# Kernel optimization log

Measured on AMD Instinct MI355X. Metric: run time of the kernel, lower is better.

## Reference

```python
"""Hybrid decoder trunk: DEPTH layers of a Griffin-style parallel-branch hybrid block.

Per layer (pre-RMSNorm everywhere, plain residual adds):
  x <- x + 1/2 * SwiGLU_1(RMSNorm(x))                     (macaron half-step FFN, before mixing)
  u  = RMSNorm(x);  z = u @ W_in   (one combined projection, columns partitioned among all head groups)
  branch A: multi-head latent attention (low-rank q / kv latents, decoupled shared rotary key), causal
  branch B: HGRN2 gated linear recurrence with state expansion and layer-wise forget lower bound (chunkwise)
  branch C: cross-attention (4 heads) into the fixed memory tokens mem
  each branch -> its own D_MODEL-wide projection; merged = sum_b sigmoid(gate_b(u)) * y_b
  x <- x + merged @ W_out                                   (single shared output projection)
  x <- x + 1/2 * SwiGLU_2(RMSNorm(x))                     (macaron half-step FFN, after mixing)
Final RMSNorm.

Inputs: x (BATCH, SEQ, D_MODEL) f32, mem (BATCH, 256, D_MODEL) f32, positions (BATCH, SEQ) int32,
plus per-layer parameters stacked on a leading DEPTH axis.
Output: (BATCH, SEQ, D_MODEL).
"""
import jax, jax.numpy as jnp
from jax import lax
import numpy as np

D_MODEL = 1024
BATCH = 4
SEQ = 4096
DEPTH = 4

MEM_LEN = 256
MLA_HEADS = 8
MLA_NOPE = 64
MLA_ROPE = 32
MLA_V = 64
Q_LORA = 384
KV_LORA = 256
ROPE_THETA = 10000.0
Q_BLOCK = 128
HG_HEADS = 4
HG_KDIM = 128
HG_VDIM = 128
HG_CHUNK = 64
MEM_HEADS = 4
MEM_HDIM = 128
D_FF = 2816
N_BRANCH = 3
NORM_EPS = 1e-6

MLA_QK = MLA_NOPE + MLA_ROPE
HG_K = HG_HEADS * HG_KDIM
HG_V = HG_HEADS * HG_VDIM
MEM_W = MEM_HEADS * MEM_HDIM
IN_SPLITS = (Q_LORA, KV_LORA, MLA_ROPE, HG_K, HG_K, HG_V, HG_V, MEM_W, N_BRANCH * D_MODEL)
D_IN = sum(IN_SPLITS)


def rmsnorm(x, g):
    xf = x.astype(jnp.float32)
    y = xf * lax.rsqrt(jnp.mean(xf * xf, axis=-1, keepdims=True) + NORM_EPS)
    return (y * g.astype(jnp.float32)).astype(x.dtype)


def swiglu(x, w_in, w_out):
    a, b = jnp.split(x @ w_in, 2, axis=-1)
    return (jax.nn.silu(a) * b) @ w_out


def split_sizes(z, sizes):
    idx = [int(v) for v in np.cumsum(sizes)[:-1]]
    return jnp.split(z, idx, axis=-1)


def apply_rope(t, cos, sin):
    tf = t.astype(jnp.float32)
    t1, t2 = jnp.split(tf, 2, axis=-1)
    out = jnp.concatenate([t1 * cos - t2 * sin, t2 * cos + t1 * sin], axis=-1)
    return out.astype(t.dtype)


def causal_mla_attention(q_nope, q_rope, k_nope, k_rope, v):
    B, S, H, _ = q_nope.shape
    nb = S // Q_BLOCK
    scale = MLA_QK ** -0.5
    k_pos = jnp.arange(S)

    def to_blocks(t):
        return jnp.moveaxis(t.reshape((B, nb, Q_BLOCK) + t.shape[2:]), 1, 0)

    def block(args):
        i, qn, qr = args
        s = jnp.einsum('bqhd,bkhd->bhqk', qn, k_nope) + jnp.einsum('bqhd,bkd->bhqk', qr, k_rope)
        s = s.astype(jnp.float32) * scale
        q_pos = i * Q_BLOCK + jnp.arange(Q_BLOCK)
        s = jnp.where(q_pos[:, None] >= k_pos[None, :], s, -jnp.inf)
        p = jax.nn.softmax(s, axis=-1).astype(v.dtype)
        return jnp.einsum('bhqk,bkhd->bqhd', p, v)

    o = lax.map(block, (jnp.arange(nb), to_blocks(q_nope), to_blocks(q_rope)))
    return jnp.moveaxis(o, 0, 1).reshape(B, S, H * MLA_V)


def mla_branch(c_q, c_kv, k_r, cos, sin, q_norm_g, kv_norm_g, w_uq, w_uk, w_uv):
    B, S, _ = c_q.shape
    q = (rmsnorm(c_q, q_norm_g) @ w_uq).reshape(B, S, MLA_HEADS, MLA_QK)
    q_nope = q[..., :MLA_NOPE]
    q_rope = apply_rope(q[..., MLA_NOPE:], cos[:, :, None, :], sin[:, :, None, :])
    k_rope = apply_rope(k_r, cos, sin)
    ckv = rmsnorm(c_kv, kv_norm_g)
    k_nope = (ckv @ w_uk).reshape(B, S, MLA_HEADS, MLA_NOPE)
    v = (ckv @ w_uv).reshape(B, S, MLA_HEADS, MLA_V)
    return causal_mla_attention(q_nope, q_rope, k_nope, k_rope, v)


def chunk_gated_recurrence(q, k, v, g):
    """S_t = diag(exp(g_t)) S_{t-1} + k_t outer v_t ; o_t = S_t^T q_t, in chunks of HG_CHUNK.
    q,k,g (B,S,H,K) float32, v (B,S,H,V) float32 -> o (B,S,H,V)."""
    B, S, H, K = q.shape
    V = v.shape[-1]
    n = S // HG_CHUNK
    causal = jnp.tril(jnp.ones((HG_CHUNK, HG_CHUNK), dtype=bool))

    def chunks(t):
        return t.reshape(B, n, HG_CHUNK, H, t.shape[-1]).transpose(1, 0, 3, 2, 4)

    def step(state, inp):
        qc, kc, vc, gc = inp
        G = jnp.cumsum(gc, axis=2)
        o_inter = jnp.einsum('bhck,bhkv->bhcv', qc * jnp.exp(G), state)
        diff = G[:, :, :, None, :] - G[:, :, None, :, :]
        decay = jnp.exp(jnp.where(causal[:, :, None], diff, -jnp.inf))
        A = jnp.einsum('bhtsk,bhsk->bhts', qc[:, :, :, None, :] * decay, kc)
        o_intra = jnp.einsum('bhts,bhsv->bhtv', A, vc)
        G_last = G[:, :, -1:, :]
        new_state = jnp.exp(G_last[:, :, 0, :])[..., None] * state + jnp.einsum(
            'bhck,bhcv->bhkv', kc * jnp.exp(G_last - G), vc)
        return new_state, o_inter + o_intra

    s0 = jnp.zeros((B, H, K, V), jnp.float32)
    _, o = lax.scan(step, s0, (chunks(q), chunks(k), chunks(v), chunks(g)))
    return o.transpose(1, 0, 3, 2, 4).reshape(B, S, H, V)


def hgrn2_branch(q, f_logit, i_in, gate, lb, o_norm_g):
    B, S, _ = q.shape
    dt = q.dtype
    qf = jax.nn.silu(q.astype(jnp.float32)).reshape(B, S, HG_HEADS, HG_KDIM)
    z = f_logit.astype(jnp.float32)
    g = jnp.logaddexp(jnp.log(lb), jnp.log1p(-lb) + jax.nn.log_sigmoid(z))
    k = (1.0 - lb) * jax.nn.sigmoid(-z)
    g = g.reshape(B, S, HG_HEADS, HG_KDIM)
    k = k.reshape(B, S, HG_HEADS, HG_KDIM)
    v = i_in.astype(jnp.float32).reshape(B, S, HG_HEADS, HG_VDIM)
    o = chunk_gated_recurrence(qf, k, v, g)
    o = rmsnorm(o, o_norm_g) * jax.nn.silu(gate.astype(jnp.float32).reshape(B, S, HG_HEADS, HG_VDIM))
    return o.reshape(B, S, HG_V).astype(dt)


def memory_branch(q, mem_n, w_mem_kv):
    B, S, _ = q.shape
    M = mem_n.shape[1]
    qh = q.reshape(B, S, MEM_HEADS, MEM_HDIM)
    k, v = jnp.split(mem_n @ w_mem_kv, 2, axis=-1)
    k = k.reshape(B, M, MEM_HEADS, MEM_HDIM)
    v = v.reshape(B, M, MEM_HEADS, MEM_HDIM)
    s = jnp.einsum('bqhd,bmhd->bhqm', qh, k).astype(jnp.float32) * (MEM_HDIM ** -0.5)
    p = jax.nn.softmax(s, axis=-1).astype(v.dtype)
    return jnp.einsum('bhqm,bmhd->bqhd', p, v).reshape(B, S, MEM_W)


def setup_inputs(seed: int = 0) -> dict:
    key = jax.random.key(seed)
    ks = jax.random.split(key, 32)
    f32 = jnp.float32

    def w(k, shape, fan_in):
        return jax.random.normal(k, shape, f32) * (fan_in ** -0.5)

    def gain(k, shape):
        return 1.0 + 0.02 * jax.random.normal(k, shape, f32)

    x = jax.random.normal(ks[0], (BATCH, SEQ, D_MODEL), f32)
    mem = jax.random.normal(ks[1], (BATCH, MEM_LEN, D_MODEL), f32)
    offsets = jax.random.randint(ks[2], (BATCH, 1), 0, 1024, dtype=jnp.int32)
    positions = offsets + jnp.arange(SEQ, dtype=jnp.int32)[None, :]
    return {
        "x": x,
        "mem": mem,
        "positions": positions,
        "ffn1_norm": gain(ks[3], (DEPTH, D_MODEL)),
        "w_ffn1_in": w(ks[4], (DEPTH, D_MODEL, 2 * D_FF), D_MODEL),
        "w_ffn1_out": w(ks[5], (DEPTH, D_FF, D_MODEL), D_FF),
        "mix_norm": gain(ks[6], (DEPTH, D_MODEL)),
        "w_in": w(ks[7], (DEPTH, D_MODEL, D_IN), D_MODEL),
        "q_lat_norm": gain(ks[8], (DEPTH, Q_LORA)),
        "kv_lat_norm": gain(ks[9], (DEPTH, KV_LORA)),
        "w_uq": w(ks[10], (DEPTH, Q_LORA, MLA_HEADS * MLA_QK), Q_LORA),
        "w_uk": w(ks[11], (DEPTH, KV_LORA, MLA_HEADS * MLA_NOPE), KV_LORA),
        "w_uv": w(ks[12], (DEPTH, KV_LORA, MLA_HEADS * MLA_V), KV_LORA),
        "w_o_mla": w(ks[13], (DEPTH, MLA_HEADS * MLA_V, D_MODEL), MLA_HEADS * MLA_V),
        "hg_lower_bounds": jax.random.normal(ks[14], (DEPTH, HG_K), f32),
        "hg_out_norm": gain(ks[15], (DEPTH, HG_VDIM)),
        "w_o_hg": w(ks[16], (DEPTH, HG_V, D_MODEL), HG_V),
        "mem_norm": gain(ks[17], (DEPTH, D_MODEL)),
        "w_mem_kv": w(ks[18], (DEPTH, D_MODEL, 2 * MEM_W), D_MODEL),
        "w_o_mem": w(ks[19], (DEPTH, MEM_W, D_MODEL), MEM_W),
        "w_out": w(ks[20], (DEPTH, D_MODEL, D_MODEL), D_MODEL),
        "ffn2_norm": gain(ks[21], (DEPTH, D_MODEL)),
        "w_ffn2_in": w(ks[22], (DEPTH, D_MODEL, 2 * D_FF), D_MODEL),
        "w_ffn2_out": w(ks[23], (DEPTH, D_FF, D_MODEL), D_FF),
        "final_norm": gain(ks[24], (D_MODEL,)),
    }


def reference(x, mem, positions, ffn1_norm, w_ffn1_in, w_ffn1_out, mix_norm, w_in,
              q_lat_norm, kv_lat_norm, w_uq, w_uk, w_uv, w_o_mla, hg_lower_bounds,
              hg_out_norm, w_o_hg, mem_norm, w_mem_kv, w_o_mem, w_out, ffn2_norm,
              w_ffn2_in, w_ffn2_out, final_norm):
    B, S, D = x.shape
    inv_freq = ROPE_THETA ** (-jnp.arange(0, MLA_ROPE, 2, dtype=jnp.float32) / MLA_ROPE)
    ang = positions.astype(jnp.float32)[..., None] * inv_freq
    cos, sin = jnp.cos(ang), jnp.sin(ang)
    lbs = jnp.cumsum(jax.nn.softmax(hg_lower_bounds.astype(jnp.float32), axis=0), axis=0)
    lbs = lbs - lbs[0:1]

    for l in range(DEPTH):
        x = x + 0.5 * swiglu(rmsnorm(x, ffn1_norm[l]), w_ffn1_in[l], w_ffn1_out[l])
        u = rmsnorm(x, mix_norm[l])
        c_q, c_kv, k_r, hq, hf, hi, hgate, mq, gate_logits = split_sizes(u @ w_in[l], IN_SPLITS)
        y_mla = mla_branch(c_q, c_kv, k_r, cos, sin, q_lat_norm[l], kv_lat_norm[l],
                           w_uq[l], w_uk[l], w_uv[l]) @ w_o_mla[l]
        y_hg = hgrn2_branch(hq, hf, hi, hgate, lbs[l], hg_out_norm[l]) @ w_o_hg[l]
        mem_n = rmsnorm(mem, mem_norm[l])
        y_mem = memory_branch(mq, mem_n, w_mem_kv[l]) @ w_o_mem[l]
        gates = jax.nn.sigmoid(gate_logits.reshape(B, S, N_BRANCH, D))
        merged = gates[:, :, 0] * y_mla + gates[:, :, 1] * y_hg + gates[:, :, 2] * y_mem
        x = x + merged @ w_out[l]
        x = x + 0.5 * swiglu(rmsnorm(x, ffn2_norm[l]), w_ffn2_in[l], w_ffn2_out[l])

    return rmsnorm(x, final_norm)
```

## Files before the change

### kernel.hip

```cpp
#include <hip/hip_runtime.h>
#include <hip/hip_cooperative_groups.h>
#include <cstdio>
#include <cstdint>
namespace cg = cooperative_groups;
#define DI __device__ __forceinline__
namespace pg8 {
#define PG8_LAS __attribute__((address_space(3)))
typedef unsigned short bf16_t;
typedef short bf16x8 __attribute__((ext_vector_type(8)));
typedef float f32x4 __attribute__((ext_vector_type(4)));
typedef unsigned u32x4 __attribute__((ext_vector_type(4)));
constexpr int BM = 256, BK = 64, HALF = 128, HTB = HALF * BK * 2  , STAGE_BYTES = 8 * HTB, NXCD = 8, WGM = 8;

__host__ __device__ __forceinline__ int lds_byte(int r, int c) { const int st = (r >> 4) * 2 + (c >> 5), rr = r & 15, cc = c & 31, ob = rr * 64 + cc * 2; return st * 1024 + (ob ^ (((ob >> 9) & 1) << 5)); }
__host__ __device__ __forceinline__ void stage_rc(int b, int& R, int& C) { const int st = b / 1024, sb = b % 1024, swz = sb ^ (((sb >> 9) & 1) << 5); R = (st >> 1) * 16 + swz / 64; C = (st & 1) * 32 + (swz % 64) / 2; }
__host__ __device__ __forceinline__ int perm32(int rho) { const int n = rho >> 4, i = rho & 15; return 8 * (i >> 2) + 4 * n + (i & 3); }

struct Unit { int pm, pn; };
struct Gemm { const bf16_t* A; const bf16_t* Bt; int M, N, K; };

struct StaticOrder {
    int nM, nN, nwg, G, c;
    __host__ __device__ void init(int M, int N, int G_, int c_) { nM = M / BM; nN = N / BM; nwg = nM * nN; G = G_; c = c_; }
    __host__ __device__ bool next(int i, Unit& u) const {
// ... 134 lines not shown
typedef float f32x2_t __attribute__((ext_vector_type(2)));
typedef __bf16 bf16x2_t __attribute__((ext_vector_type(2)));
typedef short bf16x8 __attribute__((ext_vector_type(8)));
typedef short s16x4 __attribute__((ext_vector_type(4)));
typedef unsigned u32x4 __attribute__((ext_vector_type(4)));
typedef unsigned u32x2 __attribute__((ext_vector_type(2)));

constexpr int T = 16384, D = 1024, SEQ = 4096, NBATCH = 4, DFF = 2816, DEPTH = 4, NIN = 6400, DIN = 6304;
constexpr int NTHREADS = 512, NWAVES = 8;
constexpr float EPS = 1e-6f;
constexpr float QSCALE_MLA = 0.14724498f;
constexpr float QSCALE_MEM = 0.12751743f;

constexpr size_t MiB = 1u << 20;
constexpr size_t WT_W1IN = 0;
constexpr size_t WT_W1OUT = WT_W1IN + (size_t)5632 * 1024 * 2;
constexpr size_t WT_WIN = WT_W1OUT + (size_t)1024 * 2816 * 2;
constexpr size_t WT_WUQ = WT_WIN + (size_t)NIN * 1024 * 2;
constexpr size_t WT_WUKV = WT_WUQ + (size_t)768 * 384 * 2;
constexpr size_t WT_WOMLA = WT_WUKV + (size_t)1024 * 256 * 2;
constexpr size_t WT_WOHG = WT_WOMLA + (size_t)1024 * 512 * 2;
constexpr size_t WT_WOMEM = WT_WOHG + (size_t)1024 * 512 * 2;
constexpr size_t WT_WMEMKV = WT_WOMEM + (size_t)1024 * 512 * 2;
constexpr size_t WT_WOUT = WT_WMEMKV + (size_t)1024 * 1024 * 2;
constexpr size_t WT_W2IN = WT_WOUT + (size_t)1024 * 1024 * 2;
constexpr size_t WT_W2OUT = WT_W2IN + (size_t)5632 * 1024 * 2;
constexpr size_t WT_END = WT_W2OUT + (size_t)1024 * 2816 * 2;
static_assert(WT_END <= 54 * MiB, "weights");
constexpr size_t WS_XB = 54 * MiB;
constexpr size_t WS_SSQ = WS_XB + 32 * MiB;
constexpr size_t WS_SSQQ = WS_SSQ + 1 * MiB;
constexpr size_t WS_SSQKV = WS_SSQQ + 1 * MiB;
constexpr size_t WS_COS = WS_SSQKV + 1 * MiB;
constexpr size_t WS_SIN = WS_COS + 1 * MiB;
constexpr size_t WS_LBS = WS_SIN + 1 * MiB;
constexpr size_t WS_MEMB = WS_LBS + 65536;
constexpr size_t WS_MEMRSTD = WS_MEMB + 2 * MiB;
constexpr size_t WS_MK = WS_MEMRSTD + 65536;
constexpr size_t WS_MVT = WS_MK + 1 * MiB;
constexpr size_t WS_DEC = WS_MVT + 1 * MiB;
constexpr size_t WS_MIX = WS_DEC + 1 * MiB;
constexpr size_t WS_CQ = WS_MIX;
constexpr size_t WS_CKV = WS_CQ + 12 * MiB;
constexpr size_t WS_KR = WS_CKV + 8 * MiB;
constexpr size_t WS_HQ = WS_KR + 1 * MiB;
constexpr size_t WS_GG = WS_HQ + 16 * MiB;
constexpr size_t WS_HK = WS_GG + 32 * MiB;
constexpr size_t WS_HV = WS_HK + 16 * MiB;
constexpr size_t WS_HGT = WS_HV + 16 * MiB;
constexpr size_t WS_MQ = WS_HGT + 16 * MiB;
constexpr size_t WS_GATES = WS_MQ + 16 * MiB;
constexpr size_t WS_Q = WS_GATES + 96 * MiB;
constexpr size_t WS_KC = WS_Q + 24 * MiB;
constexpr size_t WS_VT = WS_KC + 24 * MiB;
constexpr size_t WS_LT = WS_VT + 16 * MiB;
constexpr size_t WS_AO = WS_LT + 64 * MiB;
constexpr size_t WS_CTL = WS_AO + 16 * MiB;
constexpr size_t CTL_BYTES = 16384;
constexpr size_t WS_END = WS_CTL + 65536;
constexpr size_t WS_HO = WS_CQ;
constexpr size_t WS_MERGED = WS_GG;
constexpr size_t WS_MO = WS_Q;
constexpr size_t WS_H = WS_MIX;
// ... 91 lines not shown
#pragma unroll
            for (int m = 0; m < 4; ++m) {
                const int row = rowb + ai * 128 + m * 16;
                float ss = 0.f;
#pragma unroll
                for (int bj = 0; bj < 2; ++bj) {
                    const size_t off = (size_t)row * D + colb + 128 * bj;
                    const f32x4 x0 = xv[m][bj][0] + scale * acc[ai][bj][m][0], x1 = xv[m][bj][1] + scale * acc[ai][bj][m][1];
                    *(f32x4*)(X + off) = x0; *(f32x4*)(X + off + 4) = x1;
                    float o[8] = {x0.x, x0.y, x0.z, x0.w, x1.x, x1.y, x1.z, x1.w};
                    *(u32x4*)(XB + off) = pk8(o);
#pragma unroll
                    for (int e = 0; e < 8; ++e) ss += o[e] * o[e];
                }
                ss += __shfl_xor(ss, 16); ss += __shfl_xor(ss, 32);
                if (fq == 0) ssq[(size_t)row * 16 + u.pn * 4 + wc] = ss;
            }
        }
    }
};

struct EpiWin {
    static constexpr bool PERM = true, AFTER_DRAIN = false;
    const float* ssq; const float* lbs  ; const float* cosT; const float* sinT;
    bf16 *CQ, *CKV, *KC, *HQ, *HK, *HV, *HGT, *MQ, *GATES; float *GG, *SSQQ, *SSQKV;
    DI void operator()(EPI_ARGS) const {
        EPI_OPAQUE
        const int rowb = u.pm * 256 + wr * 64 + fr;
        float rs8[8]; rstd8(ssq, 16, 4, 1.0f / 1024.0f, 1.0f, rowb, fq, rs8);
#pragma unroll
        for (int ai = 0; ai < 2; ++ai)
#pragma unroll
            for (int m = 0; m < 4; ++m) {
                const int row = rowb + ai * 128 + m * 16;
                const float rs = rs8[ai * 4 + m];
#pragma unroll
                for (int bj = 0; bj < 2; ++bj) {
                    const int hh = 2 * u.pn + bj, cw = 32 * wc + 8 * fq;
                    float v[8];
#pragma unroll
                    for (int n = 0; n < 2; ++n)
#pragma unroll
                        for (int j = 0; j < 4; ++j) v[4 * n + j] = acc[ai][bj][m][n][j] * rs;
                    if (hh < 5) {
                        float ss = 0.f;
#pragma unroll
                        for (int e = 0; e < 8; ++e) ss += v[e] * v[e];
                        ss += __shfl_xor(ss, 16); ss += __shfl_xor(ss, 32);
                        if (hh < 3) { *(u32x4*)(CQ + (size_t)row * 384 + hh * 128 + cw) = pk8(v); if (fq == 0) SSQQ[(size_t)row * 16 + hh * 4 + wc] = ss; }
                        else { *(u32x4*)(CKV + (size_t)row * 256 + (hh - 3) * 128 + cw) = pk8(v); if (fq == 0) SSQKV[(size_t)row * 8 + (hh - 3) * 4 + wc] = ss; }
// ... 425 lines not shown
        for (int q4 = 0; q4 < 4; ++q4) { const f32x4 x = *(const LAS f32x4*)(Ost + t * 132 + part * 16 + q4 * 4); ov[4 * q4] = x.x; ov[4 * q4 + 1] = x.y; ov[4 * q4 + 2] = x.z; ov[4 * q4 + 3] = x.w; }
#pragma unroll
        for (int e = 0; e < 16; ++e) ss += ov[e] * ov[e];
        ss += __shfl_xor(ss, 1); ss += __shfl_xor(ss, 2); ss += __shfl_xor(ss, 4);
        const float rs = rsqrtf(ss * (1.0f / 128.0f) + EPS);
        const size_t off = (t0 + t) * 512 + hd * 128 + part * 16;
        float gt[16];
        unpk8(*(const u32x4*)(HGT + off), gt); unpk8(*(const u32x4*)(HGT + off + 8), gt + 8);
#pragma unroll
        for (int e = 0; e < 16; ++e) ov[e] = ov[e] * rs * onorm[part * 16 + e] * gt[e];
        *(u32x4*)(HO + off) = pk8(ov); *(u32x4*)(HO + off + 8) = pk8(ov + 8);
    }
    __syncthreads();
}

DI int dest_row(int mode, int n) {
    if (mode == 0) return n;
    if (mode == 1) { const int j = n < DFF ? n : n - DFF; return (j >> 7) * 256 + (n < DFF ? 0 : 128) + (j & 127); }
    if (mode == 2) { if (n < 640) return n; if (n < 672) { const int j = n - 640; return 640 + (j < 16 ? 2 * j : 2 * (j - 16) + 1); } if (n < 3232) return 768 + (n - 672); return 3328 + (n - 3232); }
    const int hd = n / 96, w = n - hd * 96; if (w < 64) return n; const int j = w - 64; return hd * 96 + 64 + (j < 16 ? 2 * j : 2 * (j - 16) + 1);
}
DI void conv_item(const float* W, int K, int N, bf16* WT, const float* gain, int mode, int row_off, LAS float* scr, int item, int lane) {
    const int nblk = N / 32, kb = item / nblk, nb = item - kb * nblk, k0 = 64 * kb, n0 = 32 * nb;
#pragma unroll 8
    for (int i = 0; i < 32; ++i) { const int kk = 2 * i + (lane >> 5); scr[kk * 33 + (lane & 31)] = W[(size_t)(k0 + kk) * N + n0 + (lane & 31)]; }
    asm volatile("s_waitcnt lgkmcnt(0)" ::: "memory");
    const int c = lane & 7;
    float gn[8];
#pragma unroll
    for (int e = 0; e < 8; ++e) gn[e] = gain ? gain[k0 + 8 * c + e] : 1.0f;
#pragma unroll
    for (int j = 0; j < 4; ++j) { const int n = (lane >> 3) + 8 * j; const LAS float* s = scr + (8 * c) * 33 + n;
        float v[8];
#pragma unroll
        for (int e = 0; e < 8; ++e) v[e] = s[e * 33] * gn[e];
        *(u32x4*)(WT + (size_t)(row_off + dest_row(mode, n0 + n)) * K + k0 + 8 * c) = pk8(v); }
    asm volatile("s_waitcnt lgkmcnt(0)" ::: "memory");
}

#define XB_TMO      128
#define XB_XCNT(j)  (256  + 64 * (j))
#define XB_XSUB(j)  (1280 + 64 * (j))
#define XB_XGEN(j)  (2304 + 64 * (j))
#define XB_TOP      3328
#define XB_TOPGEN   3392
#define XCD_BAR_WORDS 3456
#define XB_SPIN_CAP (1u << 18)
static_assert(XCD_BAR_WORDS * 4 <= CTL_BYTES, "barrier words inside the memset region");
// ... 32 lines not shown
            const unsigned og = xb_add(&bar[XB_TOP], 1u);
            const unsigned tg = og / nx;
            if (og + 1u == (tg + 1u) * nx) xb_add(&bar[XB_TOPGEN], 1u);
            else XB_SPIN(xb_ld(&bar[XB_TOPGEN]) == tg, bar);
            __builtin_amdgcn_fence(__ATOMIC_ACQUIRE, "agent");
            xb_add(&bar[XB_XGEN(b.x)], 1u);
            asm volatile("s_waitcnt vmcnt(0)" ::: "memory");
        } else {
            XB_SPIN(xb_ld(&bar[XB_XGEN(b.x)]) == gen, bar);
            __builtin_amdgcn_fence(__ATOMIC_ACQUIRE, "agent");
            asm volatile("s_waitcnt vmcnt(0)" ::: "memory");
        }
    }
    __syncthreads();
}

struct Args { const void* in[25]; float* out; unsigned char* ws; int ph_lo, ph_hi; };
typedef const __attribute__((address_space(4))) unsigned long long* ka_t;
DI unsigned long long KA(int i) { ka_t p = (ka_t)__builtin_amdgcn_kernarg_segment_ptr(); asm volatile("" : "+s"(p)); return p[i]; }
#define KIN(i) ((const float*)KA(i))
#define KOUT ((float*)KA(25))
#define KWS ((unsigned char*)KA(26))

DI void conv_layer(int l, LAS unsigned char* lds) {
    int tid_o = threadIdx.x; asm volatile("" : "+v"(tid_o)); const int tid = tid_o, wave = __builtin_amdgcn_readfirstlane(tid >> 6), lane = tid & 63;
    LAS float* scr = (LAS float*)(lds + wave * 16384);
    const int gw = blockIdx.x * NWAVES + wave, NGW = gridDim.x * NWAVES;
    unsigned char* ws = KWS;
    const float* f1n = KIN(3) + l * 1024; const float* w1i = KIN(4) + (size_t)l * 1024 * 5632; const float* w1o = KIN(5) + (size_t)l * 2816 * 1024;
    const float* mxn = KIN(6) + l * 1024; const float* win = KIN(7) + (size_t)l * 1024 * DIN;
    const float* qln = KIN(8) + l * 384; const float* kvn = KIN(9) + l * 256;
    const float* wuq = KIN(10) + (size_t)l * 384 * 768; const float* wuk = KIN(11) + (size_t)l * 256 * 512; const float* wuv = KIN(12) + (size_t)l * 256 * 512;
    const float* womla = KIN(13) + (size_t)l * 512 * 1024; const float* wohg = KIN(16) + (size_t)l * 512 * 1024;
    const float* memn = KIN(17) + l * 1024; const float* wmkv = KIN(18) + (size_t)l * 1024 * 1024; const float* womem = KIN(19) + (size_t)l * 512 * 1024;
    const float* wout = KIN(20) + (size_t)l * 1024 * 1024;
    const float* f2n = KIN(21) + l * 1024; const float* w2i = KIN(22) + (size_t)l * 1024 * 5632; const float* w2o = KIN(23) + (size_t)l * 2816 * 1024;
    constexpr int I_FI = 16 * 176, I_FO = 44 * 32, I_WIN = 16 * 197, I_UQ = 6 * 24, I_UK = 4 * 16, I_WO = 8 * 32, I_SQ = 16 * 32;
    constexpr int NITEMS = 2 * I_FI + 2 * I_FO + I_WIN + I_UQ + 2 * I_UK + 3 * I_WO + 2 * I_SQ;
    for (int it = gw; it < NITEMS; it += NGW) {
        int r = it;
        if (r < I_FI) { conv_item(w1i, 1024, 5632, (bf16*)(ws + WT_W1IN), f1n, 1, 0, scr, r, lane); continue; } r -= I_FI;
        if (r < I_FI) { conv_item(w2i, 1024, 5632, (bf16*)(ws + WT_W2IN), f2n, 1, 0, scr, r, lane); continue; } r -= I_FI;
        if (r < I_FO) { conv_item(w1o, 2816, 1024, (bf16*)(ws + WT_W1OUT), nullptr, 0, 0, scr, r, lane); continue; } r -= I_FO;
        if (r < I_FO) { conv_item(w2o, 2816, 1024, (bf16*)(ws + WT_W2OUT), nullptr, 0, 0, scr, r, lane); continue; } r -= I_FO;
        if (r < I_WIN) { conv_item(win, 1024, DIN, (bf16*)(ws + WT_WIN), mxn, 2, 0, scr, r, lane); continue; } r -= I_WIN;
        if (r < I_UQ) { conv_item(wuq, 384, 768, (bf16*)(ws + WT_WUQ), qln, 3, 0, scr, r, lane); continue; } r -= I_UQ;
        if (r < I_UK) { conv_item(wuk, 256, 512, (bf16*)(ws + WT_WUKV), kvn, 0, 0, scr, r, lane); continue; } r -= I_UK;
        if (r < I_UK) { conv_item(wuv, 256, 512, (bf16*)(ws + WT_WUKV), kvn, 0, 512, scr, r, lane); continue; } r -= I_UK;
        if (r < I_WO) { conv_item(womla, 512, 1024, (bf16*)(ws + WT_WOMLA), nullptr, 0, 0, scr, r, lane); continue; } r -= I_WO;
        if (r < I_WO) { conv_item(wohg, 512, 1024, (bf16*)(ws + WT_WOHG), nullptr, 0, 0, scr, r, lane); continue; } r -= I_WO;
        if (r < I_WO) { conv_item(womem, 512, 1024, (bf16*)(ws + WT_WOMEM), nullptr, 0, 0, scr, r, lane); continue; } r -= I_WO;
        if (r < I_SQ) { conv_item(wmkv, 1024, 1024, (bf16*)(ws + WT_WMEMKV), memn, 0, 0, scr, r, lane); continue; } r -= I_SQ;
        conv_item(wout, 1024, 1024, (bf16*)(ws + WT_WOUT), nullptr, 0, 0, scr, r, lane);
    }
    u32x4* pad = (u32x4*)(ws + WT_WIN + (size_t)672 * 1024 * 2);
    for (int i = blockIdx.x * NTHREADS + tid; i < 96 * 1024 * 2 / 16; i += gridDim.x * NTHREADS) pad[i] = (u32x4){0, 0, 0, 0};
}

DI void prep_phase() {
    int tid_o = threadIdx.x; asm volatile("" : "+v"(tid_o)); const int tid = tid_o, wave = __builtin_amdgcn_readfirstlane(tid >> 6), lane = tid & 63;
    const int gw = blockIdx.x * NWAVES + wave, NGW = gridDim.x * NWAVES;
    unsigned char* ws = KWS; float* xout = KOUT;
    const float* x = KIN(0); const float* mem = KIN(1); const int* pos = (const int*)KA(2);
    bf16* XB = (bf16*)(ws + WS_XB); float* SSQ = (float*)(ws + WS_SSQ);
    for (int m = gw; m < T; m += NGW) {
        const f32x4* xr = (const f32x4*)(x + (size_t)m * D) + lane; f32x4* orow = (f32x4*)(xout + (size_t)m * D) + lane; u32x2* xb = (u32x2*)(XB + (size_t)m * D) + lane;
        float s = 0.f;
#pragma unroll
        for (int j = 0; j < 4; ++j) { const f32x4 v = xr[64 * j]; orow[64 * j] = v; s += (v.x * v.x + v.y * v.y) + (v.z * v.z + v.w * v.w); u32x2 w; w.x = pk2(v.x, v.y); w.y = pk2(v.z, v.w); xb[64 * j] = w; }
        s = wave_sum(s);
        if (lane < 16) SSQ[(size_t)m * 16 + lane] = lane == 0 ? s : 0.f;
    }
    bf16* MEMB = (bf16*)(ws + WS_MEMB); float* MRS = (float*)(ws + WS_MEMRSTD);
    for (int m = gw; m < 1024; m += NGW) {
        const f32x4* xr = (const f32x4*)(mem + (size_t)m * D) + lane; u32x2* xb = (u32x2*)(MEMB + (size_t)m * D) + lane;
        float s = 0.f;
#pragma unroll
        for (int j = 0; j < 4; ++j) { const f32x4 v = xr[64 * j]; s += (v.x * v.x + v.y * v.y) + (v.z * v.z + v.w * v.w); u32x2 w; w.x = pk2(v.x, v.y); w.y = pk2(v.z, v.w); xb[64 * j] = w; }
        s = wave_sum(s);
// ... 15 lines not shown
        const float e0 = __expf(a0 - mx), e1 = __expf(a1 - mx), e2 = __expf(a2 - mx), e3 = __expf(a3 - mx), inv = 1.0f / (e0 + e1 + e2 + e3);
        LBS[i] = 0.f; LBS[512 + i] = e1 * inv; LBS[1024 + i] = (e1 + e2) * inv; LBS[1536 + i] = (e1 + e2 + e3) * inv;
    }
}

__global__ void __launch_bounds__(NTHREADS, 2) fwd_kernel(Args A_unused) {
    extern __shared__ __attribute__((aligned(16))) unsigned char lds_raw[];
    LAS unsigned char* lds = (LAS unsigned char*)lds_raw;
    cg::grid_group grid = cg::this_grid();
    int ph = 0;
    int lo, hi; { const unsigned long long w = KA(27); lo = (int)(unsigned)w; hi = (int)(unsigned)(w >> 32); }
#define RUN (ph >= lo && ph < hi)
    volatile LAS unsigned* bst = (volatile LAS unsigned*)(lds + 131072 + 512);
    if (threadIdx.x < 2) bst[threadIdx.x] = 0u;
    __syncthreads();
    if (threadIdx.x == 0) (void)xb_add(&((unsigned*)(KWS + WS_CTL))[XB_XCNT(xb_xcc_id())], 1u);
#define SEAM do { if (ph >= lo && ph + 1 < hi) { if (ph == 1) grid.sync(); else { XcdBarrier xb_; xb_.bar = (unsigned*)(KWS + WS_CTL); xb_.x = xb_xcc_id(); xb_.st = bst; xcd_barrier(xb_); } } ++ph; } while (0)
#define WSP(T_, name, off) T_* name = (T_*)(ws + (off))
#define REPEAT(n_) for (int rep_ = 0; rep_ < (n_); ++rep_, ((rep_ < (n_)) ? grid.sync() : (void)0))

    if (RUN) { prep_phase(); }
    ++ph;
    for (int l = 0; l < DEPTH; ++l) {
#ifndef SKIP_CONV
        if (RUN) REPEAT(REP_CONV) { conv_layer(l, lds); __syncthreads(); }
#endif
        SEAM;
#ifndef SKIP_G1
        if (RUN) REPEAT(REP_P1) { unsigned char* ws = KWS; EpiSwiglu E{(bf16*)(ws + WS_H), (const float*)(ws + WS_SSQ)}; run_gemm(lds, (const bf16*)(ws + WS_XB), (const bf16*)(ws + WT_W1IN), T, 5632, 1024, 0, E); }
#endif
        SEAM;
#ifndef SKIP_G2
        if (RUN) { unsigned char* ws = KWS; EpiResid E{KOUT, (bf16*)(ws + WS_XB), (float*)(ws + WS_SSQ), 0.5f}; run_gemm(lds, (const bf16*)(ws + WS_H), (const bf16*)(ws + WT_W1OUT), T, 1024, DFF, 0, E); }
#endif
        SEAM;
#ifndef SKIP_WIN
        if (RUN) REPEAT(REP_P3) { unsigned char* ws = KWS;
            EpiWin E{(const float*)(ws + WS_SSQ), (const float*)(ws + WS_LBS) + l * 512, (const float*)(ws + WS_COS), (const float*)(ws + WS_SIN),
                     (bf16*)(ws + WS_CQ), (bf16*)(ws + WS_CKV), (bf16*)(ws + WS_KC), (bf16*)(ws + WS_HQ), (bf16*)(ws + WS_HK), (bf16*)(ws + WS_HV), (bf16*)(ws + WS_HGT), (bf16*)(ws + WS_MQ), (bf16*)(ws + WS_GATES),
                     (float*)(ws + WS_GG), (float*)(ws + WS_SSQQ), (float*)(ws + WS_SSQKV)};
            run_gemm(lds, (const bf16*)(ws + WS_XB), (const bf16*)(ws + WT_WIN), T, NIN, 1024, 0, E); }
#endif
        SEAM;
        if (RUN) {
#ifndef SKIP_G4
            { unsigned char* ws = KWS; EpiQ E{(bf16*)(ws + WS_Q)}; run_gemm(lds, (const bf16*)(ws + WS_CQ), (const bf16*)(ws + WT_WUQ), T, 768, 384, 0, E); }
            { unsigned char* ws = KWS; EpiKV E{(bf16*)(ws + WS_KC), (bf16*)(ws + WS_VT), (const float*)(ws + WS_SSQKV)}; run_gemm(lds, (const bf16*)(ws + WS_CKV), (const bf16*)(ws + WT_WUKV), T, 1024, 256, 64, E); }
            { unsigned char* ws = KWS; EpiMemKV E{(bf16*)(ws + WS_MK), (bf16*)(ws + WS_MVT), (const float*)(ws + WS_MEMRSTD)}; run_gemm(lds, (const bf16*)(ws + WS_MEMB), (const bf16*)(ws + WT_WMEMKV), 1024, 1024, 1024, 192, E); }
#endif
#ifndef SKIP_B1
            { unsigned char* ws = KWS; const int G = (int)gridDim.x;
              for (int ch = (int)blockIdx.x; ch < 1024; ch += G) hgrn_b1(lds, ch, (float*)(ws + WS_GG), (const bf16*)(ws + WS_HK), (const bf16*)(ws + WS_HV), (float*)(ws + WS_LT), (float*)(ws + WS_DEC)); }
#endif
        }
        SEAM;
        if (RUN) {
            unsigned char* ws = KWS; int tid_o = threadIdx.x; asm volatile("" : "+v"(tid_o)); const int G = (int)gridDim.x, bid = (int)blockIdx.x, tid = tid_o;
#ifndef SKIP_MLA
            REPEAT(REP_MLA) for (int it = bid; it < 256; it += G) {
                const int bh = it >> 3, pr = it & 7, b = bh >> 3, hd = bh & 7;
#pragma unroll 1
                for (int half = 0; half < 2; ++half) {
                    const int qb = half == 0 ? 15 - pr : pr;
                    const size_t row0 = (size_t)b * SEQ + qb * 256;
                    attn_item<96, 64, true>(lds, (const bf16*)(ws + WS_Q) + row0 * 768 + hd * 96, 768, (const bf16*)(ws + WS_KC) + (size_t)bh * SEQ * 96, (const bf16*)(ws + WS_VT) + (size_t)bh * 64 * SEQ, SEQ,
                                            (bf16*)(ws + WS_AO) + row0 * 512 + hd * 64, 512, qb * 256, SEQ, (const float*)(ws + WS_SSQQ) + row0 * 16, (const float*)(ws + WS_COS) + row0 * 16, (const float*)(ws + WS_SIN) + row0 * 16);
                }
            }
#endif
            float* LT = (float*)(ws + WS_LT); const float* DEC = (const float*)(ws + WS_DEC);
            for (int gt = bid * NTHREADS + tid; gt < 16 * 16384; gt += G * NTHREADS) {
                const int bh = gt >> 14, e = gt & 16383, k = e & 127;
                float* lp = LT + (size_t)bh * 64 * 16384 + e; const float* dp = DEC + (size_t)bh * 64 * 128 + k;
                float run = 0.f;
#pragma unroll 8
                for (int c = 0; c < 64; ++c) { const float tmp = lp[(size_t)c * 16384], d = dp[c * 128]; lp[(size_t)c * 16384] = run; run = d * run + tmp; }
            }
        }
        SEAM;
        if (RUN) REPEAT(REP_P6) {
            unsigned char* ws = KWS; const int G = (int)gridDim.x, bid = (int)blockIdx.x;
#ifndef SKIP_XATT
            for (int it = bid; it < 256; it += G) {
                const int b = it >> 6, hd = (it >> 4) & 3, qb = it & 15;
                const size_t row0 = (size_t)b * SEQ + qb * 256;
                attn_item<128, 128, false>(lds, (const bf16*)(ws + WS_MQ) + row0 * 512 + hd * 128, 512, (const bf16*)(ws + WS_MK) + (size_t)(b * 4 + hd) * 256 * 128, (const bf16*)(ws + WS_MVT) + (size_t)(b * 4 + hd) * 128 * 256, 256,
                                           (bf16*)(ws + WS_MO) + row0 * 512 + hd * 128, 512, 0, 256, nullptr, nullptr, nullptr);
            }
#endif
#ifndef SKIP_B3
            const float* onorm = KIN(15) + l * 128;
            for (int ch = bid; ch < 1024; ch += G) hgrn_b3(lds, ch, (const float*)(ws + WS_GG), (const bf16*)(ws + WS_HQ), (const bf16*)(ws + WS_HK), (const bf16*)(ws + WS_HV), (const bf16*)(ws + WS_HGT), (const float*)(ws + WS_LT), onorm, (bf16*)(ws + WS_HO));
#endif
        }
        SEAM;
#ifndef SKIP_G7
        if (RUN) {
            { unsigned char* ws = KWS; EpiBranch E{(bf16*)(ws + WS_MERGED), (const bf16*)(ws + WS_GATES), 1}; run_gemm(lds, (const bf16*)(ws + WS_AO), (const bf16*)(ws + WT_WOMLA), T, 1024, 512, 0, E); }
            { unsigned char* ws = KWS; EpiBranch E{(bf16*)(ws + WS_MERGED), (const bf16*)(ws + WS_GATES) + (size_t)T * 1024, 0}; run_gemm(lds, (const bf16*)(ws + WS_HO), (const bf16*)(ws + WT_WOHG), T, 1024, 512, 0, E); }
            { unsigned char* ws = KWS; EpiBranch E{(bf16*)(ws + WS_MERGED), (const bf16*)(ws + WS_GATES) + (size_t)2 * T * 1024, 0}; run_gemm(lds, (const bf16*)(ws + WS_MO), (const bf16*)(ws + WT_WOMEM), T, 1024, 512, 0, E); }
        }
#endif
        SEAM;
#ifndef SKIP_G8
        if (RUN) { unsigned char* ws = KWS; EpiResid E{KOUT, (bf16*)(ws + WS_XB), (float*)(ws + WS_SSQ), 1.0f}; run_gemm(lds, (const bf16*)(ws + WS_MERGED), (const bf16*)(ws + WT_WOUT), T, 1024, 1024, 0, E); }
#endif
        SEAM;
#ifndef SKIP_G9
        if (RUN) { unsigned char* ws = KWS; EpiSwiglu E{(bf16*)(ws + WS_H), (const float*)(ws + WS_SSQ)}; run_gemm(lds, (const bf16*)(ws + WS_XB), (const bf16*)(ws + WT_W2IN), T, 5632, 1024, 0, E); }
#endif
        SEAM;
#ifndef SKIP_G10
        if (RUN) { unsigned char* ws = KWS; EpiResid E{KOUT, (bf16*)(ws + WS_XB), (float*)(ws + WS_SSQ), 0.5f}; run_gemm(lds, (const bf16*)(ws + WS_H), (const bf16*)(ws + WT_W2OUT), T, 1024, DFF, 0, E); }
#endif
        SEAM;
    }
    if (RUN) {
        unsigned char* ws = KWS; float* X = KOUT; const float* SSQ = (const float*)(ws + WS_SSQ);
        int tid_o = threadIdx.x; asm volatile("" : "+v"(tid_o)); const int tid = tid_o, wave = __builtin_amdgcn_readfirstlane(tid >> 6), lane = tid & 63, G = (int)gridDim.x;
        const float* fg = KIN(24);
        for (int m = (int)blockIdx.x * NWAVES + wave; m < T; m += G * NWAVES) {
            const float rs = rsqrtf(sum16(SSQ + (size_t)m * 16) * (1.0f / 1024.0f) + EPS);
            f32x4* xr = (f32x4*)(X + (size_t)m * D) + lane; const f32x4* gr = (const f32x4*)fg + lane;
#pragma unroll
            for (int j = 0; j < 4; ++j) { f32x4 v = xr[64 * j]; const f32x4 g = gr[64 * j]; v = v * rs * g; xr[64 * j] = v; }
        }
    }
#undef RUN
#undef SEAM
}

constexpr int N_PHASES = 1 + DEPTH * 11 + 1;

extern "C" void kernel_launch(void* const* d_in, const int* in_sizes, int n_in, void* d_out, int out_size, void* d_ws, size_t ws_size, hipStream_t stream) {
    static int grid = 0;
    if (grid == 0) {
        if (n_in != 25 || out_size != T * D || ws_size < WS_END) { fprintf(stderr, "kernel_launch: unexpected shapes (n_in %d out %d ws %zu need %zu)\n", n_in, out_size, ws_size, (size_t)WS_END); grid = -1; return; }
        int dev = 0, cus = 0, per_cu = 0;
        hipGetDevice(&dev);
        hipDeviceGetAttribute(&cus, hipDeviceAttributeMultiprocessorCount, dev);
        if (hipFuncSetAttribute((const void*)fwd_kernel, hipFuncAttributeMaxDynamicSharedMemorySize, LDS_BYTES) != hipSuccess) { fprintf(stderr, "kernel_launch: hipFuncSetAttribute failed\n"); grid = -1; return; }
        if (hipOccupancyMaxActiveBlocksPerMultiprocessor(&per_cu, (const void*)fwd_kernel, NTHREADS, LDS_BYTES) != hipSuccess || per_cu < 1) { fprintf(stderr, "kernel_launch: occupancy query says %d\n", per_cu); per_cu = 1; }
        (void)hipGetLastError();
        grid = cus * 1;
        if (grid <= 0) grid = 256;
    }
    if (grid < 0) return;
    if (hipMemsetAsync((char*)d_ws + WS_CTL, 0, CTL_BYTES, stream) != hipSuccess) { fprintf(stderr, "kernel_launch: memset of the barrier words failed\n"); return; }
    Args a{};
    for (int i = 0; i < 25; ++i) a.in[i] = d_in[i];
    a.out = (float*)d_out; a.ws = (unsigned char*)d_ws; a.ph_lo = 0; a.ph_hi = N_PHASES;
    void* args[] = {&a};
    hipError_t e = hipLaunchCooperativeKernel((const void*)fwd_kernel, dim3(grid), dim3(NTHREADS), args, LDS_BYTES, stream);
    if (e != hipSuccess) fprintf(stderr, "cooperative launch failed: %s (grid %d)\n", hipGetErrorString(e), grid);
}
// ... 1 lines not shown
```

Before: 6.104 ms.

## Overlap per-layer weight conversion with GEMM tail waves instead of separate phase

Removes the per-layer weight-conversion phase and its grid barrier. The conversion work now runs on workgroups that sit idle in the last partial wave of earlier GEMMs: FFN2 weights after the Win GEMM, Win weights after the FFN1 GEMM, and next-layer FFN1 weights after the FFN2-in GEMM. The memory K/V projections for all four layers are hoisted into layer 0, with a buffer sized for all layers, and conv_item now loads weights with batched nontemporal loads. The risk is that the tail work may not fit in the idle slots and could lengthen those phases.

```diff
diff --git a/kernel.hip b/kernel.hip
--- a/kernel.hip
+++ b/kernel.hip
@@ -180,12 +180,12 @@
 constexpr size_t WT_WOHG = WT_WOMLA + (size_t)1024 * 512 * 2;
 constexpr size_t WT_WOMEM = WT_WOHG + (size_t)1024 * 512 * 2;
 constexpr size_t WT_WMEMKV = WT_WOMEM + (size_t)1024 * 512 * 2;
-constexpr size_t WT_WOUT = WT_WMEMKV + (size_t)1024 * 1024 * 2;
+constexpr size_t WT_WOUT = WT_WMEMKV + (size_t)4 * 1024 * 1024 * 2;
 constexpr size_t WT_W2IN = WT_WOUT + (size_t)1024 * 1024 * 2;
 constexpr size_t WT_W2OUT = WT_W2IN + (size_t)5632 * 1024 * 2;
 constexpr size_t WT_END = WT_W2OUT + (size_t)1024 * 2816 * 2;
-static_assert(WT_END <= 54 * MiB, "weights");
-constexpr size_t WS_XB = 54 * MiB;
+static_assert(WT_END <= 60 * MiB, "weights");
+constexpr size_t WS_XB = 60 * MiB;
 constexpr size_t WS_SSQ = WS_XB + 32 * MiB;
 constexpr size_t WS_SSQQ = WS_SSQ + 1 * MiB;
 constexpr size_t WS_SSQKV = WS_SSQQ + 1 * MiB;
@@ -195,8 +195,8 @@
 constexpr size_t WS_MEMB = WS_LBS + 65536;
 constexpr size_t WS_MEMRSTD = WS_MEMB + 2 * MiB;
 constexpr size_t WS_MK = WS_MEMRSTD + 65536;
-constexpr size_t WS_MVT = WS_MK + 1 * MiB;
-constexpr size_t WS_DEC = WS_MVT + 1 * MiB;
+constexpr size_t WS_MVT = WS_MK + 4 * MiB;
+constexpr size_t WS_DEC = WS_MVT + 4 * MiB;
 constexpr size_t WS_MIX = WS_DEC + 1 * MiB;
 constexpr size_t WS_CQ = WS_MIX;
 constexpr size_t WS_CKV = WS_CQ + 12 * MiB;
@@ -334,10 +334,12 @@
 
 struct EpiWin {
     static constexpr bool PERM = true, AFTER_DRAIN = false;
-    const float* ssq; const float* lbs  ; const float* cosT; const float* sinT;
-    bf16 *CQ, *CKV, *KC, *HQ, *HK, *HV, *HGT, *MQ, *GATES; float *GG, *SSQQ, *SSQKV;
+    unsigned char* ws; const float* lbs  ;
     DI void operator()(EPI_ARGS) const {
         EPI_OPAQUE
+        const float* ssq = (const float*)(ws + WS_SSQ); const float* cosT = (const float*)(ws + WS_COS); const float* sinT = (const float*)(ws + WS_SIN);
+        bf16* CQ = (bf16*)(ws + WS_CQ); bf16* CKV = (bf16*)(ws + WS_CKV); bf16* KC = (bf16*)(ws + WS_KC); bf16* HQ = (bf16*)(ws + WS_HQ); bf16* HK = (bf16*)(ws + WS_HK); bf16* HV = (bf16*)(ws + WS_HV);
+        bf16* HGT = (bf16*)(ws + WS_HGT); bf16* MQ = (bf16*)(ws + WS_MQ); bf16* GATES = (bf16*)(ws + WS_GATES); float* GG = (float*)(ws + WS_GG); float* SSQQ = (float*)(ws + WS_SSQQ); float* SSQKV = (float*)(ws + WS_SSQKV);
         const int rowb = u.pm * 256 + wr * 64 + fr;
         float rs8[8]; rstd8(ssq, 16, 4, 1.0f / 1024.0f, 1.0f, rowb, fq, rs8);
 #pragma unroll
@@ -809,8 +811,12 @@
 }
 DI void conv_item(const float* W, int K, int N, bf16* WT, const float* gain, int mode, int row_off, LAS float* scr, int item, int lane) {
     const int nblk = N / 32, kb = item / nblk, nb = item - kb * nblk, k0 = 64 * kb, n0 = 32 * nb;
-#pragma unroll 8
-    for (int i = 0; i < 32; ++i) { const int kk = 2 * i + (lane >> 5); scr[kk * 33 + (lane & 31)] = W[(size_t)(k0 + kk) * N + n0 + (lane & 31)]; }
+    float wv[32];
+    const float* wp = W + (size_t)(k0 + (lane >> 5)) * N + n0 + (lane & 31);
+#pragma unroll
+    for (int i = 0; i < 32; ++i) wv[i] = __builtin_nontemporal_load(wp + (size_t)(2 * i) * N);
+#pragma unroll
+    for (int i = 0; i < 32; ++i) scr[(2 * i + (lane >> 5)) * 33 + (lane & 31)] = wv[i];
     asm volatile("s_waitcnt lgkmcnt(0)" ::: "memory");
     const int c = lane & 7;
     float gn[8];
@@ -889,39 +895,60 @@
 #define KOUT ((float*)KA(25))
 #define KWS ((unsigned char*)KA(26))
 
-DI void conv_layer(int l, LAS unsigned char* lds) {
+DI void conv_set(int mask, int l, int bpart, int nbparts, LAS unsigned char* lds) {
     int tid_o = threadIdx.x; asm volatile("" : "+v"(tid_o)); const int tid = tid_o, wave = __builtin_amdgcn_readfirstlane(tid >> 6), lane = tid & 63;
+    const int part = bpart * NWAVES + wave, nparts = nbparts * NWAVES, tpart = bpart * NTHREADS + tid, ntparts = nbparts * NTHREADS;
     LAS float* scr = (LAS float*)(lds + wave * 16384);
-    const int gw = blockIdx.x * NWAVES + wave, NGW = gridDim.x * NWAVES;
     unsigned char* ws = KWS;
-    const float* f1n = KIN(3) + l * 1024; const float* w1i = KIN(4) + (size_t)l * 1024 * 5632; const float* w1o = KIN(5) + (size_t)l * 2816 * 1024;
-    const float* mxn = KIN(6) + l * 1024; const float* win = KIN(7) + (size_t)l * 1024 * DIN;
-    const float* qln = KIN(8) + l * 384; const float* kvn = KIN(9) + l * 256;
-    const float* wuq = KIN(10) + (size_t)l * 384 * 768; const float* wuk = KIN(11) + (size_t)l * 256 * 512; const float* wuv = KIN(12) + (size_t)l * 256 * 512;
-    const float* womla = KIN(13) + (size_t)l * 512 * 1024; const float* wohg = KIN(16) + (size_t)l * 512 * 1024;
-    const float* memn = KIN(17) + l * 1024; const float* wmkv = KIN(18) + (size_t)l * 1024 * 1024; const float* womem = KIN(19) + (size_t)l * 512 * 1024;
-    const float* wout = KIN(20) + (size_t)l * 1024 * 1024;
-    const float* f2n = KIN(21) + l * 1024; const float* w2i = KIN(22) + (size_t)l * 1024 * 5632; const float* w2o = KIN(23) + (size_t)l * 2816 * 1024;
     constexpr int I_FI = 16 * 176, I_FO = 44 * 32, I_WIN = 16 * 197, I_UQ = 6 * 24, I_UK = 4 * 16, I_WO = 8 * 32, I_SQ = 16 * 32;
-    constexpr int NITEMS = 2 * I_FI + 2 * I_FO + I_WIN + I_UQ + 2 * I_UK + 3 * I_WO + 2 * I_SQ;
-    for (int it = gw; it < NITEMS; it += NGW) {
-        int r = it;
-        if (r < I_FI) { conv_item(w1i, 1024, 5632, (bf16*)(ws + WT_W1IN), f1n, 1, 0, scr, r, lane); continue; } r -= I_FI;
-        if (r < I_FI) { conv_item(w2i, 1024, 5632, (bf16*)(ws + WT_W2IN), f2n, 1, 0, scr, r, lane); continue; } r -= I_FI;
-        if (r < I_FO) { conv_item(w1o, 2816, 1024, (bf16*)(ws + WT_W1OUT), nullptr, 0, 0, scr, r, lane); continue; } r -= I_FO;
-        if (r < I_FO) { conv_item(w2o, 2816, 1024, (bf16*)(ws + WT_W2OUT), nullptr, 0, 0, scr, r, lane); continue; } r -= I_FO;
-        if (r < I_WIN) { conv_item(win, 1024, DIN, (bf16*)(ws + WT_WIN), mxn, 2, 0, scr, r, lane); continue; } r -= I_WIN;
-        if (r < I_UQ) { conv_item(wuq, 384, 768, (bf16*)(ws + WT_WUQ), qln, 3, 0, scr, r, lane); continue; } r -= I_UQ;
-        if (r < I_UK) { conv_item(wuk, 256, 512, (bf16*)(ws + WT_WUKV), kvn, 0, 0, scr, r, lane); continue; } r -= I_UK;
-        if (r < I_UK) { conv_item(wuv, 256, 512, (bf16*)(ws + WT_WUKV), kvn, 0, 512, scr, r, lane); continue; } r -= I_UK;
-        if (r < I_WO) { conv_item(womla, 512, 1024, (bf16*)(ws + WT_WOMLA), nullptr, 0, 0, scr, r, lane); continue; } r -= I_WO;
-        if (r < I_WO) { conv_item(wohg, 512, 1024, (bf16*)(ws + WT_WOHG), nullptr, 0, 0, scr, r, lane); continue; } r -= I_WO;
-        if (r < I_WO) { conv_item(womem, 512, 1024, (bf16*)(ws + WT_WOMEM), nullptr, 0, 0, scr, r, lane); continue; } r -= I_WO;
-        if (r < I_SQ) { conv_item(wmkv, 1024, 1024, (bf16*)(ws + WT_WMEMKV), memn, 0, 0, scr, r, lane); continue; } r -= I_SQ;
-        conv_item(wout, 1024, 1024, (bf16*)(ws + WT_WOUT), nullptr, 0, 0, scr, r, lane);
-    }
-    u32x4* pad = (u32x4*)(ws + WT_WIN + (size_t)672 * 1024 * 2);
-    for (int i = blockIdx.x * NTHREADS + tid; i < 96 * 1024 * 2 / 16; i += gridDim.x * NTHREADS) pad[i] = (u32x4){0, 0, 0, 0};
+    if (mask & 1) {
+        const float* f1n = KIN(3) + l * 1024; const float* w1i = KIN(4) + (size_t)l * 1024 * 5632; const float* w1o = KIN(5) + (size_t)l * 2816 * 1024;
+        for (int it = part; it < I_FI + I_FO; it += nparts) {
+            if (it < I_FI) conv_item(w1i, 1024, 5632, (bf16*)(ws + WT_W1IN), f1n, 1, 0, scr, it, lane);
+            else conv_item(w1o, 2816, 1024, (bf16*)(ws + WT_W1OUT), nullptr, 0, 0, scr, it - I_FI, lane);
+        }
+    }
+    if (mask & 4) {
+        const float* f2n = KIN(21) + l * 1024; const float* w2i = KIN(22) + (size_t)l * 1024 * 5632; const float* w2o = KIN(23) + (size_t)l * 2816 * 1024;
+        for (int it = part; it < I_FI + I_FO; it += nparts) {
+            if (it < I_FI) conv_item(w2i, 1024, 5632, (bf16*)(ws + WT_W2IN), f2n, 1, 0, scr, it, lane);
+            else conv_item(w2o, 2816, 1024, (bf16*)(ws + WT_W2OUT), nullptr, 0, 0, scr, it - I_FI, lane);
+        }
+    }
+    if (mask & 2) {
+        const float* mxn = KIN(6) + l * 1024; const float* win = KIN(7) + (size_t)l * 1024 * DIN;
+        for (int it = part; it < I_WIN; it += nparts) conv_item(win, 1024, DIN, (bf16*)(ws + WT_WIN), mxn, 2, 0, scr, it, lane);
+        u32x4* pad = (u32x4*)(ws + WT_WIN + (size_t)672 * 1024 * 2);
+        for (int i = tpart; i < 96 * 1024 * 2 / 16; i += ntparts) pad[i] = (u32x4){0, 0, 0, 0};
+    }
+    if (mask & 8) {
+        const float* qln = KIN(8) + l * 384; const float* kvn = KIN(9) + l * 256;
+        const float* wuq = KIN(10) + (size_t)l * 384 * 768; const float* wuk = KIN(11) + (size_t)l * 256 * 512; const float* wuv = KIN(12) + (size_t)l * 256 * 512;
+        const float* womla = KIN(13) + (size_t)l * 512 * 1024; const float* wohg = KIN(16) + (size_t)l * 512 * 1024; const float* womem = KIN(19) + (size_t)l * 512 * 1024;
+        const float* wout = KIN(20) + (size_t)l * 1024 * 1024;
+        constexpr int NIT = I_UQ + 2 * I_UK + 3 * I_WO + I_SQ;
+        for (int it = part; it < NIT; it += nparts) {
+            int r = it;
+            if (r < I_UQ) { conv_item(wuq, 384, 768, (bf16*)(ws + WT_WUQ), qln, 3, 0, scr, r, lane); continue; } r -= I_UQ;
+            if (r < I_UK) { conv_item(wuk, 256, 512, (bf16*)(ws + WT_WUKV), kvn, 0, 0, scr, r, lane); continue; } r -= I_UK;
+            if (r < I_UK) { conv_item(wuv, 256, 512, (bf16*)(ws + WT_WUKV), kvn, 0, 512, scr, r, lane); continue; } r -= I_UK;
+            if (r < I_WO) { conv_item(womla, 512, 1024, (bf16*)(ws + WT_WOMLA), nullptr, 0, 0, scr, r, lane); continue; } r -= I_WO;
+            if (r < I_WO) { conv_item(wohg, 512, 1024, (bf16*)(ws + WT_WOHG), nullptr, 0, 0, scr, r, lane); continue; } r -= I_WO;
+            if (r < I_WO) { conv_item(womem, 512, 1024, (bf16*)(ws + WT_WOMEM), nullptr, 0, 0, scr, r, lane); continue; } r -= I_WO;
+            conv_item(wout, 1024, 1024, (bf16*)(ws + WT_WOUT), nullptr, 0, 0, scr, r, lane);
+        }
+    }
+    if (mask & 16) {
+        const float* memn = KIN(17); const float* wmkv = KIN(18);
+        for (int it = part; it < 4 * I_SQ; it += nparts) { const int ll = it / I_SQ, r = it - ll * I_SQ;
+            conv_item(wmkv + (size_t)ll * 1024 * 1024, 1024, 1024, (bf16*)(ws + WT_WMEMKV) + (size_t)ll * 1024 * 1024, memn + ll * 1024, 0, 0, scr, r, lane); }
+    }
+    __syncthreads();
+}
+DI void conv_tail(int mask, int l, int nwg, LAS unsigned char* lds) {
+    const int G = (int)gridDim.x, rem = nwg % G, c = (int)blockIdx.x;
+    if (c < rem) return;
+    conv_set(mask, l, c - rem, G - rem, lds);
 }
 
 DI void prep_phase() {
@@ -983,12 +1010,19 @@
     if (RUN) { prep_phase(); }
     ++ph;
     for (int l = 0; l < DEPTH; ++l) {
-#ifndef SKIP_CONV
-        if (RUN) REPEAT(REP_CONV) { conv_layer(l, lds); __syncthreads(); }
-#endif
-        SEAM;
+        if (l == 0) {
+            if (RUN) conv_set(1 | 2 | 16, 0, (int)blockIdx.x, (int)gridDim.x, lds);
+            SEAM;
+        }
 #ifndef SKIP_G1
-        if (RUN) REPEAT(REP_P1) { unsigned char* ws = KWS; EpiSwiglu E{(bf16*)(ws + WS_H), (const float*)(ws + WS_SSQ)}; run_gemm(lds, (const bf16*)(ws + WS_XB), (const bf16*)(ws + WT_W1IN), T, 5632, 1024, 0, E); }
+        if (RUN) REPEAT(REP_P1) { unsigned char* ws = KWS; EpiSwiglu E{(bf16*)(ws + WS_H), (const float*)(ws + WS_SSQ)}; run_gemm(lds, (const bf16*)(ws + WS_XB), (const bf16*)(ws + WT_W1IN), T, 5632, 1024, 0, E);
+            if (l == 0) {
+                const int rem = (64 * 22) % (int)gridDim.x;
+#pragma unroll 1
+                for (int ll = 0; ll < DEPTH; ++ll) { unsigned char* ws2 = KWS; EpiMemKV E2{(bf16*)(ws2 + WS_MK) + (size_t)ll * 16 * 256 * 128, (bf16*)(ws2 + WS_MVT) + (size_t)ll * 16 * 128 * 256, (const float*)(ws2 + WS_MEMRSTD)};
+                    run_gemm(lds, (const bf16*)(ws2 + WS_MEMB), (const bf16*)(ws2 + WT_WMEMKV) + (size_t)ll * 1024 * 1024, 1024, 1024, 1024, (rem + 16 * ll) % (int)gridDim.x, E2); }
+            } else conv_tail(2, l, 64 * 22, lds);
+        }
 #endif
         SEAM;
 #ifndef SKIP_G2
@@ -997,17 +1031,15 @@
         SEAM;
 #ifndef SKIP_WIN
         if (RUN) REPEAT(REP_P3) { unsigned char* ws = KWS;
-            EpiWin E{(const float*)(ws + WS_SSQ), (const float*)(ws + WS_LBS) + l * 512, (const float*)(ws + WS_COS), (const float*)(ws + WS_SIN),
-                     (bf16*)(ws + WS_CQ), (bf16*)(ws + WS_CKV), (bf16*)(ws + WS_KC), (bf16*)(ws + WS_HQ), (bf16*)(ws + WS_HK), (bf16*)(ws + WS_HV), (bf16*)(ws + WS_HGT), (bf16*)(ws + WS_MQ), (bf16*)(ws + WS_GATES),
-                     (float*)(ws + WS_GG), (float*)(ws + WS_SSQQ), (float*)(ws + WS_SSQKV)};
-            run_gemm(lds, (const bf16*)(ws + WS_XB), (const bf16*)(ws + WT_WIN), T, NIN, 1024, 0, E); }
+            EpiWin E{ws, (const float*)(ws + WS_LBS) + l * 512};
+            run_gemm(lds, (const bf16*)(ws + WS_XB), (const bf16*)(ws + WT_WIN), T, NIN, 1024, 0, E);
+            conv_tail(4 | 8, l, 64 * 25, lds); }
 #endif
         SEAM;
         if (RUN) {
 #ifndef SKIP_G4
             { unsigned char* ws = KWS; EpiQ E{(bf16*)(ws + WS_Q)}; run_gemm(lds, (const bf16*)(ws + WS_CQ), (const bf16*)(ws + WT_WUQ), T, 768, 384, 0, E); }
             { unsigned char* ws = KWS; EpiKV E{(bf16*)(ws + WS_KC), (bf16*)(ws + WS_VT), (const float*)(ws + WS_SSQKV)}; run_gemm(lds, (const bf16*)(ws + WS_CKV), (const bf16*)(ws + WT_WUKV), T, 1024, 256, 64, E); }
-            { unsigned char* ws = KWS; EpiMemKV E{(bf16*)(ws + WS_MK), (bf16*)(ws + WS_MVT), (const float*)(ws + WS_MEMRSTD)}; run_gemm(lds, (const bf16*)(ws + WS_MEMB), (const bf16*)(ws + WT_WMEMKV), 1024, 1024, 1024, 192, E); }
 #endif
 #ifndef SKIP_B1
             { unsigned char* ws = KWS; const int G = (int)gridDim.x;
@@ -1045,7 +1077,7 @@
             for (int it = bid; it < 256; it += G) {
                 const int b = it >> 6, hd = (it >> 4) & 3, qb = it & 15;
                 const size_t row0 = (size_t)b * SEQ + qb * 256;
-                attn_item<128, 128, false>(lds, (const bf16*)(ws + WS_MQ) + row0 * 512 + hd * 128, 512, (const bf16*)(ws + WS_MK) + (size_t)(b * 4 + hd) * 256 * 128, (const bf16*)(ws + WS_MVT) + (size_t)(b * 4 + hd) * 128 * 256, 256,
+                attn_item<128, 128, false>(lds, (const bf16*)(ws + WS_MQ) + row0 * 512 + hd * 128, 512, (const bf16*)(ws + WS_MK) + (size_t)(l * 16 + b * 4 + hd) * 256 * 128, (const bf16*)(ws + WS_MVT) + (size_t)(l * 16 + b * 4 + hd) * 128 * 256, 256,
                                            (bf16*)(ws + WS_MO) + row0 * 512 + hd * 128, 512, 0, 256, nullptr, nullptr, nullptr);
             }
 #endif
@@ -1068,7 +1100,8 @@
 #endif
         SEAM;
 #ifndef SKIP_G9
-        if (RUN) { unsigned char* ws = KWS; EpiSwiglu E{(bf16*)(ws + WS_H), (const float*)(ws + WS_SSQ)}; run_gemm(lds, (const bf16*)(ws + WS_XB), (const bf16*)(ws + WT_W2IN), T, 5632, 1024, 0, E); }
+        if (RUN) { unsigned char* ws = KWS; EpiSwiglu E{(bf16*)(ws + WS_H), (const float*)(ws + WS_SSQ)}; run_gemm(lds, (const bf16*)(ws + WS_XB), (const bf16*)(ws + WT_W2IN), T, 5632, 1024, 0, E);
+            if (l + 1 < DEPTH) conv_tail(1, l + 1, 64 * 22, lds); }
 #endif
         SEAM;
 #ifndef SKIP_G10
@@ -1091,7 +1124,7 @@
 #undef SEAM
 }
 
-constexpr int N_PHASES = 1 + DEPTH * 11 + 1;
+constexpr int N_PHASES = 1 + 1 + DEPTH * 10 + 1;
 
 extern "C" void kernel_launch(void* const* d_in, const int* in_sizes, int n_in, void* d_out, int out_size, void* d_ws, size_t ws_size, hipStream_t stream) {
     static int grid = 0;
```

Result: faster. 5.658 ms (-7.3%).
